# Optimization experiments

Measured on AMD Instinct MI355X. Metric: run time of the kernel, lower is better.

Reference implementation:

```python
"""Hybrid decoder block: parallel head groups (Hymba-style) of RetNet chunkwise retention and S5 diagonal state-space mixing, then a squared-ReLU MLP, with Gemma-2 sandwich RMSNorm.

Inputs : x (BATCH, SEQ, D_MODEL) float32 plus learned parameters (leading DEPTH axis).
Output : (BATCH, SEQ, D_MODEL).
"""
import math
import jax, jax.numpy as jnp
from jax import lax

D_MODEL = 1024
BATCH = 4
SEQ = 8192
DEPTH = 1

D_MIX = D_MODEL
RET_WIDTH = D_MIX // 2
RET_HEADS = 4
RET_HEAD_DIM = RET_WIDTH // RET_HEADS
RET_CHUNK = 128
ROPE_BASE = 10000.0
SSM_WIDTH = D_MIX - RET_WIDTH
SSM_GROUP = 16
SSM_GROUPS = SSM_WIDTH // SSM_GROUP
SSM_STATE = 64
DT_MIN = 1e-3
DT_MAX = 1e-1
D_FF = 4 * D_MODEL
NORM_EPS = 1e-6
IN_COLS = 4 * RET_WIDTH + SSM_WIDTH


def rmsnorm(x, g):
    xf = x.astype(jnp.float32)
    y = xf * lax.rsqrt(jnp.mean(xf * xf, axis=-1, keepdims=True) + NORM_EPS) * g.astype(jnp.float32)
    return y.astype(x.dtype)


def rope(x):
    L, d = x.shape[1], x.shape[-1]
    half = d // 2
    inv_freq = ROPE_BASE ** (-jnp.arange(half, dtype=jnp.float32) / half)
    ang = jnp.arange(L, dtype=jnp.float32)[:, None] * inv_freq[None, :]
    cos = jnp.cos(ang)[None, :, None, :]
    sin = jnp.sin(ang)[None, :, None, :]
    x1, x2 = x[..., :half], x[..., half:]
    return jnp.concatenate([x1 * cos - x2 * sin, x1 * sin + x2 * cos], axis=-1)


def retention_chunkwise(q, k, v):
    """Multi-scale retention, chunkwise-recurrent form. q,k,v: (B, L, H, d) float32."""
    B, L, H, d = q.shape
    C = RET_CHUNK
    nc = L // C
    log_gamma = jnp.log(1.0 - jnp.exp(jnp.linspace(math.log(1.0 / 32), math.log(1.0 / 512), H))).astype(jnp.float32)
    q = q.reshape(B, nc, C, H, d)
    k = k.reshape(B, nc, C, H, d)
    v = v.reshape(B, nc, C, H, d)
    idx = jnp.arange(C, dtype=jnp.float32)
    diff = idx[:, None] - idx[None, :]
    decay = jnp.where(diff[None] >= 0, jnp.exp(jnp.maximum(diff, 0.0)[None] * log_gamma[:, None, None]), 0.0)
    s = jnp.einsum('bnihk,bnjhk->bnhij', q, k) * decay[None, None]
    inner = jnp.einsum('bnhij,bnjhd->bnihd', s, v)
    zeta = jnp.exp((C - 1 - idx)[None, :] * log_gamma[:, None])
    S = jnp.einsum('bnjhk,bnjhd,hj->bnhkd', k, v, zeta)
    g_chunk = jnp.exp(C * log_gamma)[None, :, None, None]

    def step(R, S_i):
        return g_chunk * R + S_i, R

    R0 = jnp.zeros((B, H, d, d), jnp.float32)
    _, R_prev = lax.scan(step, R0, jnp.moveaxis(S, 1, 0))
    R_prev = jnp.moveaxis(R_prev, 0, 1)
    xi = jnp.exp((idx + 1.0)[None, :] * log_gamma[:, None])
    cross = jnp.einsum('bnihk,bnhkd,hi->bnihd', q, R_prev, xi)
    return (inner + cross).reshape(B, L, H, d)


def head_groupnorm(y, g):
    mu = jnp.mean(y, axis=-1, keepdims=True)
    var = jnp.mean(jnp.square(y - mu), axis=-1, keepdims=True)
    yn = (y - mu) * lax.rsqrt(var + NORM_EPS)
    return yn * g.astype(jnp.float32).reshape(RET_HEADS, RET_HEAD_DIM)


def s5_scan(u, lam_re, lam_im, log_dt, b_re, b_im, c_re, c_im, d_skip):
    """S5 diagonal complex SSM, MIMO per channel group. u: (B, L, SSM_WIDTH) -> (B, L, SSM_WIDTH) float32."""
    B, L, _ = u.shape
    uf = u.astype(jnp.float32).reshape(B, L, SSM_GROUPS, SSM_GROUP)
    lam = lax.complex(jnp.minimum(lam_re.astype(jnp.float32), -1e-4), lam_im.astype(jnp.float32))
    dt = jnp.exp(log_dt.astype(jnp.float32))[:, None]
    lam_bar = jnp.exp(lam * dt)
    b_c = lax.complex(b_re.astype(jnp.float32), b_im.astype(jnp.float32))
    b_bar = ((lam_bar - 1.0) / lam)[:, :, None] * b_c
    bu = jnp.einsum('blgc,gpc->blgp', uf.astype(jnp.complex64), b_bar)
    a = jnp.broadcast_to(lam_bar, bu.shape)

    def combine(e1, e2):
        a1, x1 = e1
        a2, x2 = e2
        return a2 * a1, a2 * x1 + x2

    _, states = lax.associative_scan(combine, (a, bu), axis=1)
    c_c = lax.complex(c_re.astype(jnp.float32), c_im.astype(jnp.float32))
    y = jnp.real(jnp.einsum('blgp,gcp->blgc', states, c_c))
    y = y + d_skip.astype(jnp.float32).reshape(SSM_GROUPS, SSM_GROUP) * uf
    return y.reshape(B, L, SSM_WIDTH)


def setup_inputs(seed: int = 0) -> dict:
    key = jax.random.key(seed)
    ks = jax.random.split(key, 20)
    f32 = jnp.float32
    nrm = lambda k, shape, scale: (jax.random.normal(k, shape, f32) * scale)
    gain = lambda k, shape: 1.0 + 0.02 * jax.random.normal(k, shape, f32)
    x = jax.random.normal(ks[0], (BATCH, SEQ, D_MODEL), f32)
    lam_im_base = math.pi * jnp.arange(SSM_STATE, dtype=f32)
    return {
        "x": x,
        "norm_mix_pre": gain(ks[1], (DEPTH, D_MODEL)),
        "norm_mix_post": gain(ks[2], (DEPTH, D_MODEL)),
        "w_in": nrm(ks[3], (DEPTH, D_MODEL, IN_COLS), D_MODEL ** -0.5),
        "ret_gn_gain": gain(ks[4], (DEPTH, RET_WIDTH)),
        "ssm_lambda_re": -0.5 + 0.01 * jax.random.normal(ks[5], (DEPTH, SSM_GROUPS, SSM_STATE), f32),
        "ssm_lambda_im": lam_im_base + 0.01 * jax.random.normal(ks[6], (DEPTH, SSM_GROUPS, SSM_STATE), f32),
        "ssm_log_dt": jax.random.uniform(ks[7], (DEPTH, SSM_GROUPS), f32, math.log(DT_MIN), math.log(DT_MAX)),
        "ssm_b_re": nrm(ks[8], (DEPTH, SSM_GROUPS, SSM_STATE, SSM_GROUP), (2 * SSM_GROUP) ** -0.5),
        "ssm_b_im": nrm(ks[9], (DEPTH, SSM_GROUPS, SSM_STATE, SSM_GROUP), (2 * SSM_GROUP) ** -0.5),
        "ssm_c_re": nrm(ks[10], (DEPTH, SSM_GROUPS, SSM_GROUP, SSM_STATE), (2 * SSM_STATE) ** -0.5),
        "ssm_c_im": nrm(ks[11], (DEPTH, SSM_GROUPS, SSM_GROUP, SSM_STATE), (2 * SSM_STATE) ** -0.5),
        "ssm_d": nrm(ks[12], (DEPTH, SSM_WIDTH), 1.0),
        "w_glu": nrm(ks[13], (DEPTH, SSM_WIDTH, 2 * SSM_WIDTH), SSM_WIDTH ** -0.5),
        "w_out": nrm(ks[14], (DEPTH, D_MIX, D_MODEL), D_MIX ** -0.5),
        "norm_mlp_pre": gain(ks[15], (DEPTH, D_MODEL)),
        "norm_mlp_post": gain(ks[16], (DEPTH, D_MODEL)),
        "w_ff1": nrm(ks[17], (DEPTH, D_MODEL, D_FF), D_MODEL ** -0.5),
        "w_ff2": nrm(ks[18], (DEPTH, D_FF, D_MODEL), D_FF ** -0.5),
    }


def reference(x, norm_mix_pre, norm_mix_post, w_in, ret_gn_gain, ssm_lambda_re, ssm_lambda_im,
              ssm_log_dt, ssm_b_re, ssm_b_im, ssm_c_re, ssm_c_im, ssm_d, w_glu, w_out,
              norm_mlp_pre, norm_mlp_post, w_ff1, w_ff2):
    B, L, _ = x.shape
    for i in range(DEPTH):
        h = rmsnorm(x, norm_mix_pre[i])
        proj = h @ w_in[i]
        q, k, v, gate, u = jnp.split(proj, [RET_WIDTH, 2 * RET_WIDTH, 3 * RET_WIDTH, 4 * RET_WIDTH], axis=-1)
        heads = lambda t: t.astype(jnp.float32).reshape(B, L, RET_HEADS, RET_HEAD_DIM)
        qh = rope(heads(q))
        kh = rope(heads(k)) * (RET_HEAD_DIM ** -0.5)
        vh = heads(v)
        y_ret = head_groupnorm(retention_chunkwise(qh, kh, vh), ret_gn_gain[i]).reshape(B, L, RET_WIDTH)
        y_ret = (jax.nn.silu(gate.astype(jnp.float32)) * y_ret).astype(x.dtype)

        y_ssm = jax.nn.gelu(s5_scan(u, ssm_lambda_re[i], ssm_lambda_im[i], ssm_log_dt[i], ssm_b_re[i],
                                    ssm_b_im[i], ssm_c_re[i], ssm_c_im[i], ssm_d[i])).astype(x.dtype)
        glu_a, glu_b = jnp.split(y_ssm @ w_glu[i], 2, axis=-1)
        y_ssm = glu_a * jax.nn.sigmoid(glu_b)

        mix = jnp.concatenate([y_ret, y_ssm], axis=-1) @ w_out[i]
        x = x + rmsnorm(mix, norm_mix_post[i])

        h = rmsnorm(x, norm_mlp_pre[i])
        m = jnp.square(jax.nn.relu(h @ w_ff1[i])) @ w_ff2[i]
        x = x + rmsnorm(m, norm_mlp_post[i])
    return x
```

## Files before the change

kernel.hip:

```cpp
#include <hip/hip_runtime.h>
#include <hip/hip_cooperative_groups.h>
#include <cstdio>
namespace cg = cooperative_groups;

#ifndef N_LAUNCH_PER_PHASE
#define N_LAUNCH_PER_PHASE 0
#endif

#ifndef PROBE_DUP
#define PROBE_DUP 0
#endif
#define REPS(k) (1 + ((PROBE_DUP >> (k)) & 1))
#define LAS __attribute__((address_space(3)))
typedef unsigned short bf16_t;
typedef short bf16x8 __attribute__((ext_vector_type(8)));
typedef float f32x4 __attribute__((ext_vector_type(4)));
typedef float f32x2 __attribute__((ext_vector_type(2)));
typedef unsigned u32x4 __attribute__((ext_vector_type(4)));
typedef unsigned u32x2 __attribute__((ext_vector_type(2)));

constexpr int T = 32768, SEQ = 8192, DM = 1024, NIN = 2560, DFF = 4096;
constexpr float EPS = 1e-6f;
constexpr int NPHASE = 11;

constexpr size_t MiB = 1u << 20;
constexpr size_t WS_WIN = 1 * MiB, WS_WGLU = 6 * MiB, WS_WOUT = 7 * MiB, WS_WFF1 = 9 * MiB, WS_WFF2 = 17 * MiB;
constexpr size_t WS_ROPE = 25 * MiB, WS_TW = 29 * MiB, WS_W1S = 49 * MiB, WS_SS = 53 * MiB, WS_SS2 = 55 * MiB, WS_HINC = 57 * MiB;
constexpr size_t WS_XN = 80 * MiB;
constexpr size_t WS_QB = 144 * MiB, WS_KB = 176 * MiB, WS_VB = 208 * MiB, WS_GB = 240 * MiB, WS_AU = 272 * MiB;
constexpr size_t WS_SST = 312 * MiB, WS_RTB = 376 * MiB, WS_YSSM = 408 * MiB, WS_YMIX = 440 * MiB;
constexpr size_t WS_MIXB = 144 * MiB, WS_HID = 144 * MiB, WS_MB = 400 * MiB;

constexpr int LDS_BYTES = 147456;
constexpr int TS = 272;
constexpr int TILE_B = 128 * TS;

__device__ __forceinline__ unsigned cvt_pk_bf16(float lo, float hi) { unsigned r; asm volatile("v_cvt_pk_bf16_f32 %0, %1, %2" : "=v"(r) : "v"(lo), "v"(hi)); return r; }
__device__ __forceinline__ float bf_lo(unsigned w) { return __uint_as_float(w << 16); }
__device__ __forceinline__ float bf_hi(unsigned w) { return __uint_as_float(w & 0xffff0000u); }
__device__ __forceinline__ bf16_t f2bf(float f) { return (bf16_t)(cvt_pk_bf16(f, 0.f) & 0xffffu); }
__device__ __forceinline__ float wave_sum(float v) {
#pragma unroll
    for (int o = 1; o < 64; o <<= 1) v += __shfl_xor(v, o);
    return v;
}
#define LDS_WAIT() asm volatile("s_waitcnt lgkmcnt(0)" ::: "memory")

namespace pg8 {
constexpr int BM = 256, BK = 64, HALF = 128, HTB = HALF * BK * 2, STAGE_BYTES = 8 * HTB, NXCD = 8, WGM = 8;
__device__ __forceinline__ int lds_byte(int r, int c) { const int st = (r >> 4) * 2 + (c >> 5), rr = r & 15, cc = c & 31, ob = rr * 64 + cc * 2; return st * 1024 + (ob ^ (((ob >> 9) & 1) << 5)); }
__device__ __forceinline__ void stage_rc(int b, int& R, int& C) { const int st = b / 1024, sb = b % 1024, swz = sb ^ (((sb >> 9) & 1) << 5); R = (st >> 1) * 16 + swz / 64; C = (st & 1) * 32 + (swz % 64) / 2; }
__device__ __forceinline__ int perm32(int rho) { const int n = rho >> 4, i = rho & 15; return 8 * (i >> 2) + 4 * n + (i & 3); }

struct Unit { int pm, pn, pb; };
struct Gemm { const bf16_t* A; const bf16_t* Bt; int lda, ldb, K; size_t bsA, bsB; };

struct StaticOrder {
    int nM, nN, nwg, G, c;
    __device__ void init(int M, int N, int G_, int c_) { nM = M / BM; nN = N / BM; nwg = nM * nN; G = G_; c = c_; }
    __device__ bool next(int i, Unit& u) const {
        const long L = (long)i * G + c; if (L >= nwg) return false;
        int wgid = (int)L; { const int q = nwg / NXCD, r = nwg % NXCD, xcd = wgid % NXCD, off = wgid / NXCD; wgid = (xcd < r ? xcd * (q + 1) : r * (q + 1) + (xcd - r) * q) + off; }
        const int nig = WGM * nN, gid = wgid / nig, fm = gid * WGM, gsz = (nM - fm) < WGM ? (nM - fm) : WGM;
        u.pm = fm + ((wgid % nig) % gsz); u.pn = (wgid % nig) / gsz; u.pb = 0; return true;
    }
};
struct BatchOrder {
    int G, c;
    __device__ bool next(int i, Unit& u) const {
        const int L = i * G + c; if (L >= 256) return false;
        u.pb = L >> 3; const int r = L & 7; u.pm = r & 3; u.pn = r >> 2; return true;
    }
};

template <class Epi, class Sched>
__device__ __forceinline__ void gemm_phase(LAS unsigned char* lds, const Gemm g, const Sched& S, const Epi& E) {
    const int tid = threadIdx.x, wid = __builtin_amdgcn_readfirstlane(tid >> 6), lane = tid & 63, wr = wid >> 2, wc = wid & 3, fr = lane & 15, fq = lane >> 4;
    const int K = g.K, nt = K / BK;
    unsigned voffA[2], voffB[2];
#pragma unroll
    for (int i = 0; i < 2; ++i) { int R, C; stage_rc(tid * 16 + i * 8192, R, C); const int Rb = Epi::PERM ? ((R & ~31) + perm32(R & 31)) : R;
        voffA[i] = (unsigned)(R * g.lda + C) * 2u; voffB[i] = (unsigned)(Rb * g.ldb + C) * 2u; }
    const size_t kstep = (size_t)(BK * 2);
    const size_t hstepA = (size_t)HALF * g.lda * 2, hstepB = (size_t)HALF * g.ldb * 2;
    const size_t tstepA = 2 * hstepA, tstepB = 2 * hstepB;
    const unsigned ldsw = (unsigned)wid * 1024u;
    const int aoff = lds_byte(wr * 64 + fr, fq * 8), boff = lds_byte(wc * 32 + fr, fq * 8);
#define PG8_SA(b, h) (((b) * 2 + (h)) * HTB)
#define PG8_SB(b, h) ((4 + (b) * 2 + (h)) * HTB)
#define PG8_STAGE(bufoff, gbase, voff) do { _Pragma("unroll") for (int _i = 0; _i < 2; ++_i) \
        __builtin_amdgcn_global_load_lds((const unsigned*)((const char*)(gbase) + (voff)[_i]), (LAS unsigned*)(lds + (bufoff) + ldsw + _i * 8192), 16, 0, 0); } while (0)
#define PG8_LDA(dst, b, h) do { _Pragma("unroll") for (int m = 0; m < 4; ++m) _Pragma("unroll") for (int k = 0; k < 2; ++k) dst[m][k] = *(const LAS bf16x8*)(lds + PG8_SA(b, h) + aoff + m * 2048 + k * 1024); } while (0)
#define PG8_LDB(dst, b, h) do { _Pragma("unroll") for (int n = 0; n < 2; ++n) _Pragma("unroll") for (int k = 0; k < 2; ++k) dst[n][k] = *(const LAS bf16x8*)(lds + PG8_SB(b, h) + boff + n * 2048 + k * 1024); } while (0)
#define PG8_MMA(ai, bj, At, Bt) do { __builtin_amdgcn_s_setprio(1); _Pragma("unroll") for (int m = 0; m < 4; ++m) _Pragma("unroll") for (int n = 0; n < 2; ++n) _Pragma("unroll") for (int k = 0; k < 2; ++k) \
        acc[ai][bj][m][n] = __builtin_amdgcn_mfma_f32_16x16x32_bf16(Bt[n][k], At[m][k], acc[ai][bj][m][n], 0, 0, 0); __builtin_amdgcn_s_setprio(0); } while (0)
#define PG8_WAIT_V(n) asm volatile("s_waitcnt vmcnt(" #n ")" ::: "memory")
#define PG8_WAIT_L(n) asm volatile("s_waitcnt lgkmcnt(" #n ")" ::: "memory")
#define PG8_BAR __builtin_amdgcn_s_barrier()
#define PG8_SCHED __builtin_amdgcn_sched_barrier(0)
    Unit cur, nxt; int ui = 0;
    if (!S.next(0, cur)) return;
    f32x4 acc[2][2][4][2];
#pragma unroll
    for (int a = 0; a < 2; ++a)
// ... 263 lines not shown
#pragma unroll
    for (int ks = 0; ks < 4; ++ks) {
        bf16x8 af, bfr[8];
        if (ATR) af = frag_tr(lds_addr + offA, 32 * ks, m0, lane); else af = frag_nat(lds + offA, m0, 32 * ks, fr, fq);
        if (BTR) frags_tr8(bfr, lds_addr + offB, 32 * ks, lane);
        else {
#pragma unroll
            for (int n = 0; n < 8; ++n) bfr[n] = frag_nat(lds + offB, 16 * n, 32 * ks, fr, fq);
        }
#pragma unroll
        for (int n = 0; n < 8; ++n) acc[n] = __builtin_amdgcn_mfma_f32_16x16x32_bf16(bfr[n], af, acc[n], 0, 0, 0);
    }
}
__device__ __forceinline__ void tile_load(LAS unsigned char* dst, const bf16_t* src, int ld, int tid) {
    u32x4 v[4];
#pragma unroll
    for (int i = 0; i < 4; ++i) { const int q = tid + 512 * i, row = q >> 4, pc = q & 15; v[i] = *(const u32x4*)(src + (size_t)row * ld + pc * 8); }
#pragma unroll
    for (int i = 0; i < 4; ++i) { const int q = tid + 512 * i, row = q >> 4, pc = q & 15; *(LAS u32x4*)(dst + row * TS + pc * 16) = v[i]; }
}
__device__ __forceinline__ void tile_load_zeta(LAS unsigned char* dst, const bf16_t* src, int ld, int tid, float l2g) {
    u32x4 v[4];
#pragma unroll
    for (int i = 0; i < 4; ++i) { const int q = tid + 512 * i, row = q >> 4, pc = q & 15; v[i] = *(const u32x4*)(src + (size_t)row * ld + pc * 8); }
#pragma unroll
    for (int i = 0; i < 4; ++i) {
        const int q = tid + 512 * i, row = q >> 4, pc = q & 15; const float z = exp2f((float)(127 - row) * l2g);
        u32x4 w;
        w.x = cvt_pk_bf16(bf_lo(v[i].x) * z, bf_hi(v[i].x) * z); w.y = cvt_pk_bf16(bf_lo(v[i].y) * z, bf_hi(v[i].y) * z);
        w.z = cvt_pk_bf16(bf_lo(v[i].z) * z, bf_hi(v[i].z) * z); w.w = cvt_pk_bf16(bf_lo(v[i].w) * z, bf_hi(v[i].w) * z);
        *(LAS u32x4*)(dst + row * TS + pc * 16) = w;
    }
}
__device__ __forceinline__ float ret_log2_gamma(int h) { const float g = 1.0f - exp2f(-5.0f - (4.0f / 3.0f) * (float)h); return log2f(g); }

__device__ __forceinline__ int dest_row(int mode, int n) {
    if (mode == 1) { if (n < 1024) { const int sect = n >> 9, w = n & 511, h = w >> 7, j = w & 127; return (sect << 9) + (h << 7) + ((j & 63) << 1) + (j >> 6); } return n; }
    if (mode == 2) { const int bj = n >> 9, rem = n & 511, pn = rem >> 7, j = rem & 127; return (pn << 8) + (bj << 7) + j; }
    return n;
}
__device__ __forceinline__ void p0_transpose_item(const float* W, int K, int N, bf16_t* WT, const float* gain, int mode, LAS float* scr, int item, int lane) {
    const int nblk = N / 32, kb = item / nblk, nb = item % nblk, k0 = 64 * kb, n0 = 32 * nb;
    const float cs = (mode == 1 && n0 >= 512 && n0 < 1024) ? 0.08838834764831845f : 1.0f;
#pragma unroll 8
    for (int i = 0; i < 32; ++i) { const int kk = 2 * i + (lane >> 5); const float g = gain ? gain[k0 + kk] * cs : cs; scr[kk * 33 + (lane & 31)] = W[(size_t)(k0 + kk) * N + n0 + (lane & 31)] * g; }
    LDS_WAIT();
    const int c = lane & 7;
#pragma unroll
    for (int j = 0; j < 4; ++j) { const int n = (lane >> 3) + 8 * j; const LAS float* s = scr + (8 * c) * 33 + n;
        u32x4 o; o.x = cvt_pk_bf16(s[0 * 33], s[1 * 33]); o.y = cvt_pk_bf16(s[2 * 33], s[3 * 33]); o.z = cvt_pk_bf16(s[4 * 33], s[5 * 33]); o.w = cvt_pk_bf16(s[6 * 33], s[7 * 33]);
        *(u32x4*)(WT + (size_t)dest_row(mode, n0 + n) * K + k0 + 8 * c) = o; }
    LDS_WAIT();
}
__device__ __forceinline__ void s5_pow(float lre, float lim, float dt, float j, float& pr, float& pi) {
    const float mag = expf(j * (dt * lre)); float s, c; sincosf(j * (dt * lim), &s, &c); pr = mag * c; pi = mag * s;
}
__device__ __forceinline__ void s5_coef(float lre, float lim, float dt, float& cr, float& ci) {
    float br, bi; s5_pow(lre, lim, dt, 1.0f, br, bi); br -= 1.0f;
    const float den = lre * lre + lim * lim; cr = (br * lre + bi * lim) / den; ci = (bi * lre - br * lim) / den;
}

#define XB_TMO      128
#define XB_XCNT(j)  (256  + 64 * (j))
#define XB_XSUB(j)  (1280 + 64 * (j))
#define XB_XGEN(j)  (2304 + 64 * (j))
#define XB_TOP      3328
// ... 85 lines not shown
    float* ROPE = (float*)(ws + WS_ROPE); bf16_t* TW = (bf16_t*)(ws + WS_TW); bf16_t* W1S = (bf16_t*)(ws + WS_W1S);
    float* SS = (float*)(ws + WS_SS); float* SS2 = (float*)(ws + WS_SS2); float* HINC = (float*)(ws + WS_HINC);
    bf16_t* XN = (bf16_t*)(ws + WS_XN);
    bf16_t* QB = (bf16_t*)(ws + WS_QB); bf16_t* KB = (bf16_t*)(ws + WS_KB); bf16_t* VB = (bf16_t*)(ws + WS_VB); bf16_t* GB = (bf16_t*)(ws + WS_GB);
    bf16_t* AU = (bf16_t*)(ws + WS_AU); float* SST = (float*)(ws + WS_SST); bf16_t* RTB = (bf16_t*)(ws + WS_RTB);
    bf16_t* YSSM = (bf16_t*)(ws + WS_YSSM); bf16_t* YMIX = (bf16_t*)(ws + WS_YMIX);
    bf16_t* MIXB = (bf16_t*)(ws + WS_MIXB); bf16_t* HID = (bf16_t*)(ws + WS_HID); bf16_t* MB = (bf16_t*)(ws + WS_MB);

    if (IN(0)) for (int rep = 0; rep < REPS(0); ++rep) {
        const int gw = bx * 8 + wave, NGW = G * 8;
        {
            LAS float* scr = (LAS float*)(lds + wave * 16384);
            constexpr int I_IN = (DM / 64) * (NIN / 32), I_GLU = (512 / 64) * (1024 / 32), I_OUT = (DM / 64) * (DM / 32), I_F1 = (DM / 64) * (DFF / 32), I_F2 = (DFF / 64) * (DM / 32);
            constexpr int NITEMS = I_IN + I_GLU + I_OUT + I_F1 + I_F2;
            for (int it = gw; it < NITEMS; it += NGW) {
                int r = it;
                if (r < I_IN) { p0_transpose_item(w_in, DM, NIN, WIN, g_mix_pre, 1, scr, r, lane); continue; } r -= I_IN;
                if (r < I_GLU) { p0_transpose_item(w_glu, 512, 1024, WGLU, nullptr, 2, scr, r, lane); continue; } r -= I_GLU;
                if (r < I_OUT) { p0_transpose_item(w_out, DM, DM, WOUT, nullptr, 0, scr, r, lane); continue; } r -= I_OUT;
                if (r < I_F1) { p0_transpose_item(w_ff1, DM, DFF, WFF1, g_mlp_pre, 0, scr, r, lane); continue; } r -= I_F1;
                p0_transpose_item(w_ff2, DFF, DM, WFF2, nullptr, 0, scr, r, lane);
            }
        }
        for (int m = gw; m < T; m += NGW) {
            const f32x4* xr = (const f32x4*)(x + (size_t)m * DM) + lane;
            f32x4 v[4]; float s = 0.f;
#pragma unroll
            for (int j = 0; j < 4; ++j) { v[j] = xr[64 * j]; s += (v[j][0] * v[j][0] + v[j][1] * v[j][1]) + (v[j][2] * v[j][2] + v[j][3] * v[j][3]); }
            const float rstd = 1.0f / sqrtf(wave_sum(s) * (1.0f / DM) + EPS);
            u32x2* o8 = (u32x2*)(XN + (size_t)m * DM) + lane;
#pragma unroll
            for (int j = 0; j < 4; ++j) { u32x2 w; w.x = cvt_pk_bf16(v[j][0] * rstd, v[j][1] * rstd); w.y = cvt_pk_bf16(v[j][2] * rstd, v[j][3] * rstd); o8[64 * j] = w; }
        }
        for (int i = bx * 512 + tid; i < SEQ * 64; i += G * 512) {
            const int pos = i >> 6, j = i & 63;
            const float inv = (float)pow(10000.0, -(double)j / 64.0);
            const float ang = (float)pos * inv; float s, c; sincosf(ang, &s, &c);
            *(f32x2*)(ROPE + (size_t)i * 2) = (f32x2){c, s};
        }
        for (int i = bx * 512 + tid; i < 32 * 32 * 64; i += G * 512) {
            {
                const int q = i & 63, t = (i >> 6) & 31, g = i >> 11;
                const float lre = fminf(lam_re[g * 64 + q], -1e-4f), lim = lam_im[g * 64 + q], dt = expf(log_dt[g]);
                float pr, pi; s5_pow(lre, lim, dt, (float)(t + 1), pr, pi);
#pragma unroll 4
                for (int c = 0; c < 16; ++c) {
                    const float cr = c_re[(g * 16 + c) * 64 + q], ci = c_im[(g * 16 + c) * 64 + q];
                    const float zr = cr * pr - ci * pi, zi = cr * pi + ci * pr;
                    bf16_t* row = TW + (size_t)(g * 512 + t * 16 + c) * 640 + 512;
                    row[q] = f2bf(zr); row[64 + q] = f2bf(-zi);
                }
            }
            {
                const int s = i & 31, p = (i >> 5) & 63, g = i >> 11;
                const float lre = fminf(lam_re[g * 64 + p], -1e-4f), lim = lam_im[g * 64 + p], dt = expf(log_dt[g]);
                float pr, pi, cr, ci; s5_pow(lre, lim, dt, (float)(31 - s), pr, pi); s5_coef(lre, lim, dt, cr, ci);
                const float wr_ = pr * cr - pi * ci, wi_ = pr * ci + pi * cr;
                float zr[16], zi[16];
#pragma unroll
                for (int c = 0; c < 16; ++c) { const float br = b_re[(g * 64 + p) * 16 + c], bi = b_im[(g * 64 + p) * 16 + c]; zr[c] = wr_ * br - wi_ * bi; zi[c] = wr_ * bi + wi_ * br; }
                u32x4* o0 = (u32x4*)(W1S + (size_t)(g * 128 + p) * 512 + s * 16);
                u32x4* o1 = (u32x4*)(W1S + (size_t)(g * 128 + 64 + p) * 512 + s * 16);
                u32x4 w;
                w.x = cvt_pk_bf16(zr[0], zr[1]); w.y = cvt_pk_bf16(zr[2], zr[3]); w.z = cvt_pk_bf16(zr[4], zr[5]); w.w = cvt_pk_bf16(zr[6], zr[7]); o0[0] = w;
                w.x = cvt_pk_bf16(zr[8], zr[9]); w.y = cvt_pk_bf16(zr[10], zr[11]); w.z = cvt_pk_bf16(zr[12], zr[13]); w.w = cvt_pk_bf16(zr[14], zr[15]); o0[1] = w;
                w.x = cvt_pk_bf16(zi[0], zi[1]); w.y = cvt_pk_bf16(zi[2], zi[3]); w.z = cvt_pk_bf16(zi[4], zi[5]); w.w = cvt_pk_bf16(zi[6], zi[7]); o1[0] = w;
                w.x = cvt_pk_bf16(zi[8], zi[9]); w.y = cvt_pk_bf16(zi[10], zi[11]); w.z = cvt_pk_bf16(zi[12], zi[13]); w.w = cvt_pk_bf16(zi[14], zi[15]); o1[1] = w;
            }
        }
        __syncthreads();
        {
            LAS float* cp = (LAS float*)(lds + 8 * 16384) + (tid >> 8) * 128;
            const int half = tid >> 8, t256 = tid & 255;
            for (int it = bx; it < 1024; it += G) {
                const int g = it >> 5, jj = 2 * (it & 31) + half - 31;
                if (t256 < 64 && jj >= 0 && jj <= 31) {
                    const int p = t256;
                    const float lre = fminf(lam_re[g * 64 + p], -1e-4f), lim = lam_im[g * 64 + p], dt = expf(log_dt[g]);
                    float pr, pi, cr, ci; s5_pow(lre, lim, dt, (float)jj, pr, pi); s5_coef(lre, lim, dt, cr, ci);
                    cp[p] = pr * cr - pi * ci; cp[64 + p] = pr * ci + pi * cr;
                }
                __syncthreads();
                if (jj <= 31) {
                    const int c = t256 >> 4, c2 = t256 & 15; float val = 0.f;
                    if (jj >= 0) {
                        for (int p = 0; p < 64; ++p) {
                            const float xr_ = cp[p], xi_ = cp[64 + p];
                            const float br = b_re[(g * 64 + p) * 16 + c2], bi = b_im[(g * 64 + p) * 16 + c2];
                            const float zr = xr_ * br - xi_ * bi, zi = xr_ * bi + xi_ * br;
                            val += c_re[(g * 16 + c) * 64 + p] * zr - c_im[(g * 16 + c) * 64 + p] * zi;
                        }
                    }
                    const bf16_t bv = f2bf(val);
                    const int tlo = jj >= 0 ? jj : 0, thi = jj >= 0 ? 31 : 31 + jj;
                    for (int t = tlo; t <= thi; ++t) TW[(size_t)(g * 512 + t * 16 + c) * 640 + (t - jj) * 16 + c2] = bv;
                }
                __syncthreads();
            }
        }
    }
    SEAM(0);

    if (IN(1)) for (int rep = 0; rep < REPS(1); ++rep) {
        pg8::Gemm g{XN, WIN, DM, DM, DM, 0, 0}; pg8::StaticOrder S; S.init(T, NIN, G, bx);
        pg8::EpiInProj E{QB, KB, VB, GB, AU, ROPE};
        pg8::gemm_phase(lds, g, S, E);
    }
    SEAM(1);

    if (IN(2)) for (int rep = 0; rep < REPS(2); ++rep) {
        const int fr = lane & 15, fq = lane >> 4;
        for (int it = bx; it < 256; it += G) {
            const int g = it >> 3, rt = it & 7;
            f32x4 acc[8];
#pragma unroll
            for (int n = 0; n < 8; ++n) acc[n] = (f32x4){0.f, 0.f, 0.f, 0.f};
            for (int kt = 0; kt < 4; ++kt) {
                tile_load(lds, AU + (size_t)(g * 1024 + rt * 128) * 640 + kt * 128, 640, tid);
                tile_load(lds + TILE_B, W1S + (size_t)(g * 128) * 512 + kt * 128, 512, tid);
                __syncthreads();
                mma128<false, false>(acc, lds, lds_addr, 0, TILE_B, 16 * wave, lane);
                __syncthreads();
            }
            float* o = HINC + ((size_t)(g * 1024 + rt * 128 + 16 * wave + fr)) * 128 + 4 * fq;
#pragma unroll
            for (int n = 0; n < 8; ++n) *(f32x4*)(o + 16 * n) = acc[n];
        }
        for (int it = bx; it < 1024; it += G) {
            const int n = it & 63, h = (it >> 6) & 3, b = it >> 8;
            const float l2g = ret_log2_gamma(h);
            const size_t tok0 = (size_t)b * SEQ + n * 128;
            tile_load(lds, KB + tok0 * 512 + h * 128, 512, tid);
            tile_load_zeta(lds + TILE_B, VB + tok0 * 512 + h * 128, 512, tid, l2g);
            __syncthreads();
            f32x4 acc[8];
#pragma unroll
            for (int nb = 0; nb < 8; ++nb) acc[nb] = (f32x4){0.f, 0.f, 0.f, 0.f};
            mma128<true, true>(acc, lds, lds_addr, TILE_B, 0, 16 * wave, lane);
            float* o = SST + (size_t)it * 16384 + (16 * wave + fr) * 128 + 4 * fq;
#pragma unroll
            for (int nb = 0; nb < 8; ++nb) *(f32x4*)(o + 16 * nb) = acc[nb];
            __syncthreads();
        }
    }
    SEAM(2);

    if (IN(3)) for (int rep = 0; rep < REPS(3); ++rep) {
        for (int idx = bx * 512 + tid; idx < 16 * 8192; idx += G * 512) {
            const int bh = idx >> 13, e2 = idx & 8191, h = bh & 3;
            const float gch = exp2f(128.0f * ret_log2_gamma(h));
            const float* sp = SST + (size_t)bh * 64 * 16384 + 2 * e2;
            unsigned* rp = (unsigned*)(RTB + (size_t)bh * 64 * 16384 + 2 * e2);
            float r0 = 0.f, r1 = 0.f;
            for (int n0 = 0; n0 < 64; n0 += 8) {
                f32x2 s[8];
#pragma unroll
                for (int j = 0; j < 8; ++j) s[j] = *(const f32x2*)(sp + (size_t)(n0 + j) * 16384);
#pragma unroll
                for (int j = 0; j < 8; ++j) { rp[(size_t)(n0 + j) * 8192] = cvt_pk_bf16(r0, r1); r0 = gch * r0 + s[j][0]; r1 = gch * r1 + s[j][1]; }
            }
        }
        {
            LAS float* X = (LAS float*)lds;
            for (int it = bx; it < 128; it += G) {
                const int b = it >> 5, g = it & 31, p = tid & 63, seg = tid >> 6;
                const float lre = fminf(lam_re[g * 64 + p], -1e-4f), lim = lam_im[g * 64 + p], dt = expf(log_dt[g]);
                float ar, ai, Ar, Ai; s5_pow(lre, lim, dt, 32.0f, ar, ai); s5_pow(lre, lim, dt, 1024.0f, Ar, Ai);
                const float* hp = HINC + ((size_t)(g * 1024 + b * 256 + seg * 32)) * 128 + p;
                float xr = 0.f, xi = 0.f;
                for (int i = 0; i < 32; ++i) { const float hr = hp[(size_t)i * 128], hi_ = hp[(size_t)i * 128 + 64]; const float nr = ar * xr - ai * xi + hr, ni = ar * xi + ai * xr + hi_; xr = nr; xi = ni; }
                X[(seg * 64 + p) * 2] = xr; X[(seg * 64 + p) * 2 + 1] = xi;
                __syncthreads();
                float cr = 0.f, ci = 0.f;
                for (int s = 0; s < seg; ++s) { const float tr = X[(s * 64 + p) * 2], ti = X[(s * 64 + p) * 2 + 1]; const float nr = Ar * cr - Ai * ci + tr, ni = Ar * ci + Ai * cr + ti; cr = nr; ci = ni; }
                bf16_t* op = AU + ((size_t)(g * 1024 + b * 256 + seg * 32)) * 640 + 512 + p;
                xr = cr; xi = ci;
                for (int i = 0; i < 32; ++i) {
                    op[(size_t)i * 640] = f2bf(xr); op[(size_t)i * 640 + 64] = f2bf(xi);
                    const float hr = hp[(size_t)i * 128], hi_ = hp[(size_t)i * 128 + 64]; const float nr = ar * xr - ai * xi + hr, ni = ar * xi + ai * xr + hi_; xr = nr; xi = ni;
                }
                __syncthreads();
            }
        }
    }
    SEAM(3);

    if (IN(4)) for (int rep = 0; rep < REPS(4); ++rep) {
        {
            pg8::Gemm g{AU, TW, 640, 640, 640, (size_t)1024 * 640, (size_t)512 * 640}; pg8::BatchOrder S{G, bx};
            pg8::EpiSsm E{AU, d_skip, YSSM};
            pg8::gemm_phase(lds, g, S, E);
        }
        const int fr = lane & 15, fq = lane >> 4;
        constexpr int OQ = 0, OK_ = TILE_B, OV = 2 * TILE_B, OR = 3 * TILE_B;
        for (int it = bx; it < 1024; it += G) {
            const int n = it & 63, h = (it >> 6) & 3, b = it >> 8;
            const float l2g = ret_log2_gamma(h);
            const size_t tok0 = (size_t)b * SEQ + n * 128;
            tile_load(lds + OQ, QB + tok0 * 512 + h * 128, 512, tid);
            tile_load(lds + OK_, KB + tok0 * 512 + h * 128, 512, tid);
            tile_load(lds + OV, VB + tok0 * 512 + h * 128, 512, tid);
            tile_load(lds + OR, RTB + (size_t)it * 16384, 128, tid);
            __syncthreads();
            const int i = 16 * wave + fr;
            f32x4 sc[8];
#pragma unroll
            for (int nb = 0; nb < 8; ++nb) sc[nb] = (f32x4){0.f, 0.f, 0.f, 0.f};
            mma128<false, false>(sc, lds, lds_addr, OQ, OK_, 16 * wave, lane);
            __syncthreads();
#pragma unroll
            for (int nb = 0; nb < 8; ++nb) {
                f32x4 pv;
#pragma unroll
                for (int e = 0; e < 4; ++e) { const int j = 16 * nb + 4 * fq + e; pv[e] = (i >= j) ? sc[nb][e] * exp2f((float)(i - j) * l2g) : 0.f; }
                u32x2 w; w.x = cvt_pk_bf16(pv[0], pv[1]); w.y = cvt_pk_bf16(pv[2], pv[3]);
                *(LAS u32x2*)(lds + OK_ + i * TS + (16 * nb + 4 * fq) * 2) = w;
            }
            LDS_WAIT();
            __syncthreads();
            f32x4 a1[8], a2[8];
#pragma unroll
            for (int nb = 0; nb < 8; ++nb) { a1[nb] = (f32x4){0.f, 0.f, 0.f, 0.f}; a2[nb] = (f32x4){0.f, 0.f, 0.f, 0.f}; }
            mma128<false, true>(a1, lds, lds_addr, OK_, OV, 16 * wave, lane);
            mma128<false, false>(a2, lds, lds_addr, OQ, OR, 16 * wave, lane);
            const float xi = exp2f((float)(i + 1) * l2g);
            float s1 = 0.f, s2 = 0.f;
#pragma unroll
            for (int nb = 0; nb < 8; ++nb)
#pragma unroll
                for (int e = 0; e < 4; ++e) { const float o = a1[nb][e] + xi * a2[nb][e]; a1[nb][e] = o; s1 += o; s2 += o * o; }
            s1 += __shfl_xor(s1, 16); s1 += __shfl_xor(s1, 32); s2 += __shfl_xor(s2, 16); s2 += __shfl_xor(s2, 32);
            const float mu = s1 * (1.0f / 128.0f), var = fmaxf(s2 * (1.0f / 128.0f) - mu * mu, 0.f), rs = 1.0f / sqrtf(var + EPS);
            const size_t tok = tok0 + i;
#pragma unroll
            for (int nb = 0; nb < 8; ++nb) {
                const int d = 16 * nb + 4 * fq;
                const u32x2 gw = *(const u32x2*)(GB + tok * 512 + h * 128 + d);
                const f32x4 gg = *(const f32x4*)(gn_gain + h * 128 + d);
                const float g0 = bf_lo(gw.x), g1 = bf_hi(gw.x), g2 = bf_lo(gw.y), g3 = bf_hi(gw.y);
                const float y0 = (a1[nb][0] - mu) * rs * gg[0] * (g0 / (1.0f + __expf(-g0)));
                const float y1 = (a1[nb][1] - mu) * rs * gg[1] * (g1 / (1.0f + __expf(-g1)));
                const float y2 = (a1[nb][2] - mu) * rs * gg[2] * (g2 / (1.0f + __expf(-g2)));
                const float y3 = (a1[nb][3] - mu) * rs * gg[3] * (g3 / (1.0f + __expf(-g3)));
                u32x2 w; w.x = cvt_pk_bf16(y0, y1); w.y = cvt_pk_bf16(y2, y3);
                *(u32x2*)(YMIX + tok * 1024 + h * 128 + d) = w;
            }
            __syncthreads();
        }
    }
    SEAM(4);

    if (IN(5)) for (int rep = 0; rep < REPS(5); ++rep) {
        pg8::Gemm g{YSSM, WGLU, 512, 512, 512, 0, 0}; pg8::StaticOrder S; S.init(T, 1024, G, bx);
        pg8::EpiGlu E{YMIX};
        pg8::gemm_phase(lds, g, S, E);
    }
    SEAM(5);

    if (IN(6)) for (int rep = 0; rep < REPS(6); ++rep) {
        pg8::Gemm g{YMIX, WOUT, DM, DM, DM, 0, 0}; pg8::StaticOrder S; S.init(T, DM, G, bx);
        pg8::EpiSS E{MIXB, SS};
        pg8::gemm_phase(lds, g, S, E);
    }
    SEAM(6);

    if (IN(7)) for (int rep = 0; rep < REPS(7); ++rep) {
        const int gw = bx * 8 + wave, NGW = G * 8;
        for (int m = gw; m < T; m += NGW) {
            const f32x4* sp = (const f32x4*)(SS + (size_t)m * 16);
            const f32x4 p0 = sp[0], p1 = sp[1], p2 = sp[2], p3 = sp[3];
            const float ssum = ((p0[0] + p0[1]) + (p0[2] + p0[3])) + ((p1[0] + p1[1]) + (p1[2] + p1[3])) + ((p2[0] + p2[1]) + (p2[2] + p2[3])) + ((p3[0] + p3[1]) + (p3[2] + p3[3]));
            const float rstd = 1.0f / sqrtf(ssum * (1.0f / DM) + EPS);
            const f32x4* xr = (const f32x4*)(x + (size_t)m * DM) + lane;
            const u32x2* mr = (const u32x2*)(MIXB + (size_t)m * DM) + lane;
            const f32x4* gr = (const f32x4*)g_mix_post + lane;
            f32x4* orow = (f32x4*)(out + (size_t)m * DM) + lane;
            f32x4 v[4]; float s = 0.f;
#pragma unroll
            for (int j = 0; j < 4; ++j) {
                const f32x4 xv = xr[64 * j], gv = gr[64 * j]; const u32x2 mw = mr[64 * j];
                v[j][0] = xv[0] + bf_lo(mw.x) * rstd * gv[0]; v[j][1] = xv[1] + bf_hi(mw.x) * rstd * gv[1];
                v[j][2] = xv[2] + bf_lo(mw.y) * rstd * gv[2]; v[j][3] = xv[3] + bf_hi(mw.y) * rstd * gv[3];
                s += (v[j][0] * v[j][0] + v[j][1] * v[j][1]) + (v[j][2] * v[j][2] + v[j][3] * v[j][3]);
                orow[64 * j] = v[j];
            }
            const float rstd1 = 1.0f / sqrtf(wave_sum(s) * (1.0f / DM) + EPS);
            u32x2* o8 = (u32x2*)(XN + (size_t)m * DM) + lane;
#pragma unroll
            for (int j = 0; j < 4; ++j) { u32x2 w; w.x = cvt_pk_bf16(v[j][0] * rstd1, v[j][1] * rstd1); w.y = cvt_pk_bf16(v[j][2] * rstd1, v[j][3] * rstd1); o8[64 * j] = w; }
        }
    }
    SEAM(7);

    if (IN(8)) for (int rep = 0; rep < REPS(8); ++rep) {
        pg8::Gemm g{XN, WFF1, DM, DM, DM, 0, 0}; pg8::StaticOrder S; S.init(T, DFF, G, bx);
        pg8::EpiRelu2 E{HID};
        pg8::gemm_phase(lds, g, S, E);
    }
    SEAM(8);

    if (IN(9)) for (int rep = 0; rep < REPS(9); ++rep) {
        pg8::Gemm g{HID, WFF2, DFF, DFF, DFF, 0, 0}; pg8::StaticOrder S; S.init(T, DM, G, bx);
        pg8::EpiSS E{MB, SS2};
        pg8::gemm_phase(lds, g, S, E);
    }
    SEAM(9);

    if (IN(10)) {
        const int gw = bx * 8 + wave, NGW = G * 8;
        for (int m = gw; m < T; m += NGW) {
            const f32x4* sp = (const f32x4*)(SS2 + (size_t)m * 16);
            const f32x4 p0 = sp[0], p1 = sp[1], p2 = sp[2], p3 = sp[3];
            const float ssum = ((p0[0] + p0[1]) + (p0[2] + p0[3])) + ((p1[0] + p1[1]) + (p1[2] + p1[3])) + ((p2[0] + p2[1]) + (p2[2] + p2[3])) + ((p3[0] + p3[1]) + (p3[2] + p3[3]));
            const float rstd = 1.0f / sqrtf(ssum * (1.0f / DM) + EPS);
            const u32x2* mr = (const u32x2*)(MB + (size_t)m * DM) + lane;
            const f32x4* gr = (const f32x4*)g_mlp_post + lane;
            f32x4* orow = (f32x4*)(out + (size_t)m * DM) + lane;
#pragma unroll
            for (int j = 0; j < 4; ++j) {
                f32x4 xv = orow[64 * j]; const f32x4 gv = gr[64 * j]; const u32x2 mw = mr[64 * j];
                xv[0] += bf_lo(mw.x) * rstd * gv[0]; xv[1] += bf_hi(mw.x) * rstd * gv[1];
                xv[2] += bf_lo(mw.y) * rstd * gv[2]; xv[3] += bf_hi(mw.y) * rstd * gv[3];
                orow[64 * j] = xv;
            }
        }
    }
#undef IN
#undef SEAM
}

extern "C" void kernel_launch(void* const* d_in, const int* in_sizes, int n_in, void* d_out, int out_size, void* d_ws, size_t ws_size, hipStream_t stream) {
    static int grid = 0;
    if (grid == 0) {
        int dev = 0, cus = 0, per_cu = 0;
        hipGetDevice(&dev);
        hipDeviceGetAttribute(&cus, hipDeviceAttributeMultiprocessorCount, dev);
        hipFuncSetAttribute((const void*)fwd_kernel, hipFuncAttributeMaxDynamicSharedMemorySize, LDS_BYTES);
        if (hipOccupancyMaxActiveBlocksPerMultiprocessor(&per_cu, (const void*)fwd_kernel, 512, LDS_BYTES) != hipSuccess || per_cu < 1) per_cu = 1;
        (void)hipGetLastError();
        grid = cus * per_cu;
        if (grid <= 0) grid = 256;
    }
    Args a{};
    for (int i = 0; i < 19; ++i) a.in[i] = (const float*)d_in[i];
    a.out = (float*)d_out; a.ws = (unsigned char*)d_ws;
#if N_LAUNCH_PER_PHASE
    for (int ph = 0; ph < NPHASE; ++ph) {
        a.ph_lo = ph; a.ph_hi = ph + 1;
        void* args[] = {&a};
        hipError_t e = hipLaunchCooperativeKernel((const void*)fwd_kernel, dim3(grid), dim3(512), args, LDS_BYTES, stream);
        if (e != hipSuccess) { fprintf(stderr, "cooperative launch (phase %d) failed: %s (grid %d)\n", ph, hipGetErrorString(e), grid); break; }
    }
#else
    a.ph_lo = 0; a.ph_hi = NPHASE;
    (void)hipMemsetAsync(d_ws, 0, 16384, stream);
// ... 13 lines not shown
```

Baseline: 1.177 ms.

## Prefetch retention tiles into registers, rebuild S5 kernel table, drop mid residual write

```diff
diff --git a/kernel.hip b/kernel.hip
--- a/kernel.hip
+++ b/kernel.hip
@@ -7,6 +7,9 @@
 #define N_LAUNCH_PER_PHASE 0
 #endif
 
+#ifndef PROBE_P4_PART
+#define PROBE_P4_PART 0
+#endif
 #ifndef PROBE_DUP
 #define PROBE_DUP 0
 #endif
@@ -28,8 +31,11 @@
 constexpr size_t WS_ROPE = 25 * MiB, WS_TW = 29 * MiB, WS_W1S = 49 * MiB, WS_SS = 53 * MiB, WS_SS2 = 55 * MiB, WS_HINC = 57 * MiB;
 constexpr size_t WS_XN = 80 * MiB;
 constexpr size_t WS_QB = 144 * MiB, WS_KB = 176 * MiB, WS_VB = 208 * MiB, WS_GB = 240 * MiB, WS_AU = 272 * MiB;
-constexpr size_t WS_SST = 312 * MiB, WS_RTB = 376 * MiB, WS_YSSM = 408 * MiB, WS_YMIX = 440 * MiB;
-constexpr size_t WS_MIXB = 144 * MiB, WS_HID = 144 * MiB, WS_MB = 400 * MiB;
+constexpr size_t WS_SST = 312 * MiB, WS_RTB = 376 * MiB, WS_YSSM = 408 * MiB;
+constexpr size_t WS_YMIX = 312 * MiB;
+constexpr size_t WS_HID = 144 * MiB;
+constexpr size_t WS_MIXB = 400 * MiB;
+constexpr size_t WS_MB = 80 * MiB;
 
 constexpr int LDS_BYTES = 147456;
 constexpr int TS = 272;
@@ -69,7 +75,8 @@
     int G, c;
     __device__ bool next(int i, Unit& u) const {
         const int L = i * G + c; if (L >= 256) return false;
-        u.pb = L >> 3; const int r = L & 7; u.pm = r & 3; u.pn = r >> 2; return true;
+        const int xcd = L & 7, slot = L >> 3;
+        u.pb = xcd * 4 + (slot >> 3); const int r = slot & 7; u.pm = r & 3; u.pn = r >> 2; return true;
     }
 };
 
@@ -399,6 +406,24 @@
         *(LAS u32x4*)(dst + row * TS + pc * 16) = w;
     }
 }
+__device__ __forceinline__ void tile_issue(u32x4 (&v)[4], const bf16_t* src, int ld, int tid) {
+#pragma unroll
+    for (int i = 0; i < 4; ++i) { const int q = tid + 512 * i, row = q >> 4, pc = q & 15; v[i] = *(const u32x4*)(src + (size_t)row * ld + pc * 8); }
+}
+__device__ __forceinline__ void tile_commit(LAS unsigned char* dst, const u32x4 (&v)[4], int tid) {
+#pragma unroll
+    for (int i = 0; i < 4; ++i) { const int q = tid + 512 * i, row = q >> 4, pc = q & 15; *(LAS u32x4*)(dst + row * TS + pc * 16) = v[i]; }
+}
+__device__ __forceinline__ void tile_commit_zeta(LAS unsigned char* dst, const u32x4 (&v)[4], int tid, float l2g) {
+#pragma unroll
+    for (int i = 0; i < 4; ++i) {
+        const int q = tid + 512 * i, row = q >> 4, pc = q & 15; const float z = exp2f((float)(127 - row) * l2g);
+        u32x4 w;
+        w.x = cvt_pk_bf16(bf_lo(v[i].x) * z, bf_hi(v[i].x) * z); w.y = cvt_pk_bf16(bf_lo(v[i].y) * z, bf_hi(v[i].y) * z);
+        w.z = cvt_pk_bf16(bf_lo(v[i].z) * z, bf_hi(v[i].z) * z); w.w = cvt_pk_bf16(bf_lo(v[i].w) * z, bf_hi(v[i].w) * z);
+        *(LAS u32x4*)(dst + row * TS + pc * 16) = w;
+    }
+}
 __device__ __forceinline__ float ret_log2_gamma(int h) { const float g = 1.0f - exp2f(-5.0f - (4.0f / 3.0f) * (float)h); return log2f(g); }
 
 __device__ __forceinline__ int dest_row(int mode, int n) {
@@ -550,9 +575,10 @@
 #pragma unroll
             for (int j = 0; j < 4; ++j) { u32x2 w; w.x = cvt_pk_bf16(v[j][0] * rstd, v[j][1] * rstd); w.y = cvt_pk_bf16(v[j][2] * rstd, v[j][3] * rstd); o8[64 * j] = w; }
         }
+        const float rope_inv = (float)pow(10000.0, -(double)(tid & 63) / 64.0);
         for (int i = bx * 512 + tid; i < SEQ * 64; i += G * 512) {
-            const int pos = i >> 6, j = i & 63;
-            const float inv = (float)pow(10000.0, -(double)j / 64.0);
+            const int pos = i >> 6;
+            const float inv = rope_inv;
             const float ang = (float)pos * inv; float s, c; sincosf(ang, &s, &c);
             *(f32x2*)(ROPE + (size_t)i * 2) = (f32x2){c, s};
         }
@@ -586,32 +612,44 @@
                 w.x = cvt_pk_bf16(zi[8], zi[9]); w.y = cvt_pk_bf16(zi[10], zi[11]); w.z = cvt_pk_bf16(zi[12], zi[13]); w.w = cvt_pk_bf16(zi[14], zi[15]); o1[1] = w;
             }
         }
+        for (int i = bx * 512 + tid; i < 16384 * 64; i += G * 512) {
+            const int piece = i & 63, row = i >> 6, t = (row >> 4) & 31;
+            if (piece >= 2 * (t + 1)) *(u32x4*)(TW + (size_t)row * 640 + piece * 8) = (u32x4){0u, 0u, 0u, 0u};
+        }
         __syncthreads();
         {
-            LAS float* cp = (LAS float*)(lds + 8 * 16384) + (tid >> 8) * 128;
-            const int half = tid >> 8, t256 = tid & 255;
-            for (int it = bx; it < 1024; it += G) {
-                const int g = it >> 5, jj = 2 * (it & 31) + half - 31;
-                if (t256 < 64 && jj >= 0 && jj <= 31) {
-                    const int p = t256;
+            LAS float* Bre = (LAS float*)lds; LAS float* Bim = Bre + 1024; LAS float* Cre = Bre + 2048; LAS float* Cim = Bre + 3072;
+            LAS float* cpr = Bre + 4096; LAS float* cpi = cpr + 256;
+            for (int it = bx; it < 256; it += G) {
+                const int g = it >> 3, jq = it & 7;
+                {
+                    const int q0 = tid, q1 = tid + 512;
+                    const float* s0 = (q0 < 256 ? b_re : b_im) + g * 1024 + (q0 & 255) * 4;
+                    const float* s1 = (q1 < 768 ? c_re : c_im) + g * 1024 + (q1 & 255) * 4;
+                    *(LAS f32x4*)(Bre + q0 * 4) = *(const f32x4*)s0;
+                    *(LAS f32x4*)(Bre + q1 * 4) = *(const f32x4*)s1;
+                }
+                if (tid < 256) {
+                    const int p = tid & 63, jl = tid >> 6;
                     const float lre = fminf(lam_re[g * 64 + p], -1e-4f), lim = lam_im[g * 64 + p], dt = expf(log_dt[g]);
-                    float pr, pi, cr, ci; s5_pow(lre, lim, dt, (float)jj, pr, pi); s5_coef(lre, lim, dt, cr, ci);
-                    cp[p] = pr * cr - pi * ci; cp[64 + p] = pr * ci + pi * cr;
+                    float pr, pi, cr, ci; s5_pow(lre, lim, dt, (float)(4 * jq + jl), pr, pi); s5_coef(lre, lim, dt, cr, ci);
+                    cpr[jl * 64 + p] = pr * cr - pi * ci; cpi[jl * 64 + p] = pr * ci + pi * cr;
                 }
                 __syncthreads();
-                if (jj <= 31) {
-                    const int c = t256 >> 4, c2 = t256 & 15; float val = 0.f;
-                    if (jj >= 0) {
-                        for (int p = 0; p < 64; ++p) {
-                            const float xr_ = cp[p], xi_ = cp[64 + p];
-                            const float br = b_re[(g * 64 + p) * 16 + c2], bi = b_im[(g * 64 + p) * 16 + c2];
-                            const float zr = xr_ * br - xi_ * bi, zi = xr_ * bi + xi_ * br;
-                            val += c_re[(g * 16 + c) * 64 + p] * zr - c_im[(g * 16 + c) * 64 + p] * zi;
-                        }
+                {
+                    const int cc = tid & 255, c = cc >> 4, c2 = cc & 15, jh = tid >> 8;
+                    float v0 = 0.f, v1 = 0.f;
+#pragma unroll 8
+                    for (int p = 0; p < 64; ++p) {
+                        const float cr = Cre[c * 64 + p], ci = Cim[c * 64 + p], br = Bre[p * 16 + c2], bi = Bim[p * 16 + c2];
+                        const float mr = cr * br - ci * bi, mi = cr * bi + ci * br;
+                        v0 += mr * cpr[(2 * jh) * 64 + p] - mi * cpi[(2 * jh) * 64 + p];
+                        v1 += mr * cpr[(2 * jh + 1) * 64 + p] - mi * cpi[(2 * jh + 1) * 64 + p];
                     }
-                    const bf16_t bv = f2bf(val);
-                    const int tlo = jj >= 0 ? jj : 0, thi = jj >= 0 ? 31 : 31 + jj;
-                    for (int t = tlo; t <= thi; ++t) TW[(size_t)(g * 512 + t * 16 + c) * 640 + (t - jj) * 16 + c2] = bv;
+                    const int jj0 = 4 * jq + 2 * jh;
+                    const bf16_t w0 = f2bf(v0), w1 = f2bf(v1);
+                    for (int t = jj0; t < 32; ++t) TW[(size_t)(g * 512 + t * 16 + c) * 640 + (t - jj0) * 16 + c2] = w0;
+                    for (int t = jj0 + 1; t < 32; ++t) TW[(size_t)(g * 512 + t * 16 + c) * 640 + (t - jj0 - 1) * 16 + c2] = w1;
                 }
                 __syncthreads();
             }
@@ -630,13 +668,16 @@
         const int fr = lane & 15, fq = lane >> 4;
         for (int it = bx; it < 256; it += G) {
             const int g = it >> 3, rt = it & 7;
+            const bf16_t* pA = AU + (size_t)(g * 1024 + rt * 128) * 640; const bf16_t* pB = W1S + (size_t)(g * 128) * 512;
             f32x4 acc[8];
 #pragma unroll
             for (int n = 0; n < 8; ++n) acc[n] = (f32x4){0.f, 0.f, 0.f, 0.f};
+            u32x4 ra[4], rb[4];
+            tile_issue(ra, pA, 640, tid); tile_issue(rb, pB, 512, tid);
             for (int kt = 0; kt < 4; ++kt) {
-                tile_load(lds, AU + (size_t)(g * 1024 + rt * 128) * 640 + kt * 128, 640, tid);
-                tile_load(lds + TILE_B, W1S + (size_t)(g * 128) * 512 + kt * 128, 512, tid);
+                tile_commit(lds, ra, tid); tile_commit(lds + TILE_B, rb, tid);
                 __syncthreads();
+                if (kt < 3) { tile_issue(ra, pA + (kt + 1) * 128, 640, tid); tile_issue(rb, pB + (kt + 1) * 128, 512, tid); }
                 mma128<false, false>(acc, lds, lds_addr, 0, TILE_B, 16 * wave, lane);
                 __syncthreads();
             }
@@ -644,21 +685,28 @@
 #pragma unroll
             for (int n = 0; n < 8; ++n) *(f32x4*)(o + 16 * n) = acc[n];
         }
-        for (int it = bx; it < 1024; it += G) {
-            const int n = it & 63, h = (it >> 6) & 3, b = it >> 8;
-            const float l2g = ret_log2_gamma(h);
-            const size_t tok0 = (size_t)b * SEQ + n * 128;
-            tile_load(lds, KB + tok0 * 512 + h * 128, 512, tid);
-            tile_load_zeta(lds + TILE_B, VB + tok0 * 512 + h * 128, 512, tid, l2g);
-            __syncthreads();
-            f32x4 acc[8];
-#pragma unroll
-            for (int nb = 0; nb < 8; ++nb) acc[nb] = (f32x4){0.f, 0.f, 0.f, 0.f};
-            mma128<true, true>(acc, lds, lds_addr, TILE_B, 0, 16 * wave, lane);
-            float* o = SST + (size_t)it * 16384 + (16 * wave + fr) * 128 + 4 * fq;
-#pragma unroll
-            for (int nb = 0; nb < 8; ++nb) *(f32x4*)(o + 16 * nb) = acc[nb];
-            __syncthreads();
+        {
+            u32x4 rk[4], rv[4];
+            int it = bx;
+#define R1_ISSUE(IT) do { const int n_ = (IT) & 63, h_ = ((IT) >> 6) & 3, b_ = (IT) >> 8; const size_t t0_ = (size_t)b_ * SEQ + n_ * 128; \
+                tile_issue(rk, KB + t0_ * 512 + h_ * 128, 512, tid); tile_issue(rv, VB + t0_ * 512 + h_ * 128, 512, tid); } while (0)
+            if (it < 1024) R1_ISSUE(it);
+            for (; it < 1024; it += G) {
+                const int h = (it >> 6) & 3;
+                const float l2g = ret_log2_gamma(h);
+                tile_commit(lds, rk, tid); tile_commit_zeta(lds + TILE_B, rv, tid, l2g);
+                __syncthreads();
+                if (it + G < 1024) R1_ISSUE(it + G);
+                f32x4 acc[8];
+#pragma unroll
+                for (int nb = 0; nb < 8; ++nb) acc[nb] = (f32x4){0.f, 0.f, 0.f, 0.f};
+                mma128<true, true>(acc, lds, lds_addr, TILE_B, 0, 16 * wave, lane);
+                float* o = SST + (size_t)it * 16384 + (16 * wave + fr) * 128 + 4 * fq;
+#pragma unroll
+                for (int nb = 0; nb < 8; ++nb) *(f32x4*)(o + 16 * nb) = acc[nb];
+                __syncthreads();
+            }
+#undef R1_ISSUE
         }
     }
     SEAM(2);
@@ -704,22 +752,28 @@
     SEAM(3);
 
     if (IN(4)) for (int rep = 0; rep < REPS(4); ++rep) {
-        {
+        const bool solo = (hi - lo == 1);
+        if (!(solo && PROBE_P4_PART == 2)) {
             pg8::Gemm g{AU, TW, 640, 640, 640, (size_t)1024 * 640, (size_t)512 * 640}; pg8::BatchOrder S{G, bx};
             pg8::EpiSsm E{AU, d_skip, YSSM};
             pg8::gemm_phase(lds, g, S, E);
         }
         const int fr = lane & 15, fq = lane >> 4;
         constexpr int OQ = 0, OK_ = TILE_B, OV = 2 * TILE_B, OR = 3 * TILE_B;
-        for (int it = bx; it < 1024; it += G) {
+        u32x4 rq[4], rk[4], rv[4], rr[4];
+        int it = bx;
+#define R3_ISSUE(IT) do { const int n_ = (IT) & 63, h_ = ((IT) >> 6) & 3, b_ = (IT) >> 8; const size_t t0_ = (size_t)b_ * SEQ + n_ * 128; \
+            tile_issue(rq, QB + t0_ * 512 + h_ * 128, 512, tid); tile_issue(rk, KB + t0_ * 512 + h_ * 128, 512, tid); \
+            tile_issue(rv, VB + t0_ * 512 + h_ * 128, 512, tid); tile_issue(rr, RTB + (size_t)(IT) * 16384, 128, tid); } while (0)
+        if (solo && PROBE_P4_PART == 1) it = 1024;
+        if (it < 1024) R3_ISSUE(it);
+        for (; it < 1024; it += G) {
             const int n = it & 63, h = (it >> 6) & 3, b = it >> 8;
             const float l2g = ret_log2_gamma(h);
             const size_t tok0 = (size_t)b * SEQ + n * 128;
-            tile_load(lds + OQ, QB + tok0 * 512 + h * 128, 512, tid);
-            tile_load(lds + OK_, KB + tok0 * 512 + h * 128, 512, tid);
-            tile_load(lds + OV, VB + tok0 * 512 + h * 128, 512, tid);
-            tile_load(lds + OR, RTB + (size_t)it * 16384, 128, tid);
+            tile_commit(lds + OQ, rq, tid); tile_commit(lds + OK_, rk, tid); tile_commit(lds + OV, rv, tid); tile_commit(lds + OR, rr, tid);
             __syncthreads();
+            if (it + G < 1024) R3_ISSUE(it + G);
             const int i = 16 * wave + fr;
             f32x4 sc[8];
 #pragma unroll
@@ -766,6 +820,7 @@
             __syncthreads();
         }
     }
+#undef R3_ISSUE
     SEAM(4);
 
     if (IN(5)) for (int rep = 0; rep < REPS(5); ++rep) {
@@ -792,7 +847,6 @@
             const f32x4* xr = (const f32x4*)(x + (size_t)m * DM) + lane;
             const u32x2* mr = (const u32x2*)(MIXB + (size_t)m * DM) + lane;
             const f32x4* gr = (const f32x4*)g_mix_post + lane;
-            f32x4* orow = (f32x4*)(out + (size_t)m * DM) + lane;
             f32x4 v[4]; float s = 0.f;
 #pragma unroll
             for (int j = 0; j < 4; ++j) {
@@ -800,7 +854,6 @@
                 v[j][0] = xv[0] + bf_lo(mw.x) * rstd * gv[0]; v[j][1] = xv[1] + bf_hi(mw.x) * rstd * gv[1];
                 v[j][2] = xv[2] + bf_lo(mw.y) * rstd * gv[2]; v[j][3] = xv[3] + bf_hi(mw.y) * rstd * gv[3];
                 s += (v[j][0] * v[j][0] + v[j][1] * v[j][1]) + (v[j][2] * v[j][2] + v[j][3] * v[j][3]);
-                orow[64 * j] = v[j];
             }
             const float rstd1 = 1.0f / sqrtf(wave_sum(s) * (1.0f / DM) + EPS);
             u32x2* o8 = (u32x2*)(XN + (size_t)m * DM) + lane;
@@ -827,18 +880,20 @@
     if (IN(10)) {
         const int gw = bx * 8 + wave, NGW = G * 8;
         for (int m = gw; m < T; m += NGW) {
-            const f32x4* sp = (const f32x4*)(SS2 + (size_t)m * 16);
-            const f32x4 p0 = sp[0], p1 = sp[1], p2 = sp[2], p3 = sp[3];
-            const float ssum = ((p0[0] + p0[1]) + (p0[2] + p0[3])) + ((p1[0] + p1[1]) + (p1[2] + p1[3])) + ((p2[0] + p2[1]) + (p2[2] + p2[3])) + ((p3[0] + p3[1]) + (p3[2] + p3[3]));
-            const float rstd = 1.0f / sqrtf(ssum * (1.0f / DM) + EPS);
+            const f32x4 pa = *((const f32x4*)(SS + (size_t)m * 16) + (lane & 3)), pb = *((const f32x4*)(SS2 + (size_t)m * 16) + (lane & 3));
+            float sa = (pa[0] + pa[1]) + (pa[2] + pa[3]), sb = (pb[0] + pb[1]) + (pb[2] + pb[3]);
+            sa += __shfl_xor(sa, 1); sa += __shfl_xor(sa, 2); sb += __shfl_xor(sb, 1); sb += __shfl_xor(sb, 2);
+            const float rstd1 = 1.0f / sqrtf(sa * (1.0f / DM) + EPS), rstd2 = 1.0f / sqrtf(sb * (1.0f / DM) + EPS);
+            const f32x4* xr = (const f32x4*)(x + (size_t)m * DM) + lane;
+            const u32x2* ar = (const u32x2*)(MIXB + (size_t)m * DM) + lane;
             const u32x2* mr = (const u32x2*)(MB + (size_t)m * DM) + lane;
-            const f32x4* gr = (const f32x4*)g_mlp_post + lane;
+            const f32x4* g1r = (const f32x4*)g_mix_post + lane; const f32x4* g2r = (const f32x4*)g_mlp_post + lane;
             f32x4* orow = (f32x4*)(out + (size_t)m * DM) + lane;
 #pragma unroll
             for (int j = 0; j < 4; ++j) {
-                f32x4 xv = orow[64 * j]; const f32x4 gv = gr[64 * j]; const u32x2 mw = mr[64 * j];
-                xv[0] += bf_lo(mw.x) * rstd * gv[0]; xv[1] += bf_hi(mw.x) * rstd * gv[1];
-                xv[2] += bf_lo(mw.y) * rstd * gv[2]; xv[3] += bf_hi(mw.y) * rstd * gv[3];
+                f32x4 xv = xr[64 * j]; const f32x4 ga = g1r[64 * j], gb = g2r[64 * j]; const u32x2 aw = ar[64 * j], mw = mr[64 * j];
+                xv[0] = (xv[0] + bf_lo(aw.x) * rstd1 * ga[0]) + bf_lo(mw.x) * rstd2 * gb[0]; xv[1] = (xv[1] + bf_hi(aw.x) * rstd1 * ga[1]) + bf_hi(mw.x) * rstd2 * gb[1];
+                xv[2] = (xv[2] + bf_lo(aw.y) * rstd1 * ga[2]) + bf_lo(mw.y) * rstd2 * gb[2]; xv[3] = (xv[3] + bf_hi(aw.y) * rstd1 * ga[3]) + bf_hi(mw.y) * rstd2 * gb[3];
                 orow[64 * j] = xv;
             }
         }
```

Result: faster. 1.132 ms (-3.8%).
